# Performance work log

Hardware: AMD Instinct MI355X
Metric: run time of the kernel (lower is better)

Reference implementation:

```python
"""Hybrid decoder trunk: 2 layers of an interleaved + parallel hybrid.

Even layers: one combined input projection feeds two parallel head groups,
  (A) a causal multi-scale pooling mixer (PoolFormer style, windows 2/4/8/16) and
  (B) multi-head latent attention (DeepSeek-V3 style: low-rank q / kv latents,
      decoupled shared rotary key), whose outputs are concatenated into one
      output projection.
Odd layers: a Griffin / Hawk recurrent block (combined projection -> GeLU gate branch
  and x branch -> width-4 causal depthwise conv -> RG-LRU scan), one output projection.
Every layer then cross-attends (4 heads) into 256 memory tokens and applies a dense
SwiGLU FFN. Pre-RMSNorm before every sub-layer, plain residual adds, final RMSNorm.

Inputs:  x (BATCH, SEQ, D_MODEL) f32, mem (BATCH, 256, D_MODEL) f32,
         positions (BATCH, SEQ) int32, plus all weights.
Output:  (BATCH, SEQ, D_MODEL).
"""
import jax, jax.numpy as jnp
from jax import lax

D_MODEL = 1024
BATCH = 2
SEQ = 16384
DEPTH = 2

N_EVEN = (DEPTH + 1) // 2
N_ODD = DEPTH // 2

POOL_DIM = D_MODEL // 2
POOL_WINDOWS = (2, 4, 8, 16)
N_POOL_GROUPS = len(POOL_WINDOWS)
POOL_GROUP_DIM = POOL_DIM // N_POOL_GROUPS

MLA_HEADS = 8
QK_NOPE_DIM = 64
QK_ROPE_DIM = 32
QK_DIM = QK_NOPE_DIM + QK_ROPE_DIM
V_HEAD_DIM = 64
Q_LORA_RANK = 256
KV_LORA_RANK = 128
ROPE_BASE = 10000.0
Q_BLOCK = 128

EVEN_IN_DIM = POOL_DIM + Q_LORA_RANK + KV_LORA_RANK + QK_ROPE_DIM
EVEN_MIX_DIM = POOL_DIM + MLA_HEADS * V_HEAD_DIM

LRU_WIDTH = D_MODEL
LRU_HEADS = 4
LRU_HEAD_DIM = LRU_WIDTH // LRU_HEADS
CONV_WIDTH = 4
LRU_C = 8.0

MEM_TOKENS = 256
MEM_HEADS = 4
MEM_HEAD_DIM = D_MODEL // MEM_HEADS

D_FF = -(-8 * D_MODEL // (3 * 256)) * 256

RMS_EPS = 1e-6
NEG_INF = -1e30


def rms_norm(x, g):
    xf = x.astype(jnp.float32)
    y = xf * lax.rsqrt(jnp.mean(xf * xf, axis=-1, keepdims=True) + RMS_EPS)
    return (y * g).astype(x.dtype)


def rope_tables(positions):
    inv_freq = ROPE_BASE ** (-jnp.arange(0, QK_ROPE_DIM, 2, dtype=jnp.float32) / QK_ROPE_DIM)
    ang = positions.astype(jnp.float32)[..., None] * inv_freq
    return jnp.cos(ang), jnp.sin(ang)


def apply_rope(t, cos, sin):
    t1, t2 = jnp.split(t.astype(jnp.float32), 2, axis=-1)
    out = jnp.concatenate([t1 * cos - t2 * sin, t2 * cos + t1 * sin], axis=-1)
    return out.astype(t.dtype)


def pool_mixer(u, pool_w, pool_scale):
    B, S, _ = u.shape
    ug = u.reshape(B, S, N_POOL_GROUPS, POOL_GROUP_DIM)
    uf = ug.astype(jnp.float32)
    csum = jnp.concatenate([jnp.zeros((B, 1, N_POOL_GROUPS, POOL_GROUP_DIM), jnp.float32),
                            jnp.cumsum(uf, axis=1)], axis=1)
    t = jnp.arange(S)
    means = []
    for g, w in enumerate(POOL_WINDOWS):
        lo = jnp.maximum(t + 1 - w, 0)
        win_sum = csum[:, 1:, g] - csum[:, lo, g]
        cnt = jnp.minimum(t + 1, w).astype(jnp.float32)
        means.append(win_sum / cnt[None, :, None])
    pooled = (jnp.stack(means, axis=2) - uf).astype(u.dtype)
    y = jnp.einsum('bsgc,gcd->bsgd', pooled, pool_w).reshape(B, S, POOL_DIM)
    return y * pool_scale.astype(y.dtype)


def mla_causal_attention(q_nope, q_rope, k_nope, k_rope, v):
    B, S, H, _ = q_nope.shape
    nb = S // Q_BLOCK
    qn = q_nope.reshape(B, nb, Q_BLOCK, H, QK_NOPE_DIM).transpose(1, 0, 2, 3, 4)
    qr = q_rope.reshape(B, nb, Q_BLOCK, H, QK_ROPE_DIM).transpose(1, 0, 2, 3, 4)
    starts = jnp.arange(nb, dtype=jnp.int32) * Q_BLOCK
    kpos = jnp.arange(S, dtype=jnp.int32)
    scale = QK_DIM ** -0.5

    def one_block(args):
        qn_b, qr_b, start = args
        s = (jnp.einsum('bqhd,bkhd->bhqk', qn_b, k_nope).astype(jnp.float32)
             + jnp.einsum('bqhr,bkr->bhqk', qr_b, k_rope).astype(jnp.float32)) * scale
        qpos = start + jnp.arange(Q_BLOCK, dtype=jnp.int32)
        mask = kpos[None, :] <= qpos[:, None]
        s = jnp.where(mask[None, None], s, NEG_INF)
        p = jax.nn.softmax(s, axis=-1).astype(v.dtype)
        return jnp.einsum('bhqk,bkhd->bqhd', p, v)

    out = lax.map(one_block, (qn, qr, starts))
    return out.transpose(1, 0, 2, 3, 4).reshape(B, S, H * V_HEAD_DIM)


def even_mixer(h, cos, sin, w_in, pool_w, pool_scale, q_norm, w_q_up, kv_norm, w_kv_up, w_out):
    B, S, _ = h.shape
    z = h @ w_in
    u, cq, ckv, kr = jnp.split(z, [POOL_DIM, POOL_DIM + Q_LORA_RANK,
                                   POOL_DIM + Q_LORA_RANK + KV_LORA_RANK], axis=-1)
    y_pool = pool_mixer(u, pool_w, pool_scale)
    q = (rms_norm(cq, q_norm) @ w_q_up).reshape(B, S, MLA_HEADS, QK_DIM)
    q_nope, q_rope = jnp.split(q, [QK_NOPE_DIM], axis=-1)
    kv = (rms_norm(ckv, kv_norm) @ w_kv_up).reshape(B, S, MLA_HEADS, QK_NOPE_DIM + V_HEAD_DIM)
    k_nope, v = jnp.split(kv, [QK_NOPE_DIM], axis=-1)
    q_rope = apply_rope(q_rope, cos[:, :, None, :], sin[:, :, None, :])
    k_rope = apply_rope(kr, cos, sin)
    y_att = mla_causal_attention(q_nope, q_rope, k_nope, k_rope, v)
    return jnp.concatenate([y_pool, y_att], axis=-1) @ w_out


def causal_depthwise_conv(xb, conv_w, conv_b):
    y = lax.conv_general_dilated(xb, conv_w[:, None, :].astype(xb.dtype), window_strides=(1,),
                                 padding=((CONV_WIDTH - 1, 0),),
                                 dimension_numbers=('NWC', 'WIO', 'NWC'),
                                 feature_group_count=xb.shape[-1])
    return y + conv_b.astype(y.dtype)


def linear_scan_combine(c1, c2):
    a1, b1 = c1
    a2, b2 = c2
    return a1 * a2, a2 * b1 + b2


def odd_mixer(h, reset, w_in, conv_w, conv_b, w_rgate, b_rgate, w_igate, b_igate, lam, w_out):
    B, S, _ = h.shape
    z = h @ w_in
    gate_branch, xb = jnp.split(z, [LRU_WIDTH], axis=-1)
    xb = causal_depthwise_conv(xb, conv_w, conv_b)
    xg = xb.reshape(B, S, LRU_HEADS, LRU_HEAD_DIM)
    r = jax.nn.sigmoid(jnp.einsum('bshc,hcd->bshd', xg, w_rgate).reshape(B, S, LRU_WIDTH) + b_rgate)
    i = jax.nn.sigmoid(jnp.einsum('bshc,hcd->bshd', xg, w_igate).reshape(B, S, LRU_WIDTH) + b_igate)
    log_a = -LRU_C * r.astype(jnp.float32) * jax.nn.softplus(-lam.astype(jnp.float32))
    a = jnp.exp(log_a)
    mult = jnp.sqrt(jnp.maximum(-jnp.expm1(2.0 * log_a), 0.0))
    a = jnp.where(reset, 0.0, a)
    mult = jnp.where(reset, 1.0, mult)
    b = mult * (i * xb).astype(jnp.float32)
    _, hseq = lax.associative_scan(linear_scan_combine, (a, b), axis=1)
    y = jax.nn.gelu(gate_branch) * hseq.astype(h.dtype)
    return y @ w_out


def mem_cross_attention(h, mem, norm_mem, w_q, w_kv, w_o):
    B, S, _ = h.shape
    m = rms_norm(mem, norm_mem)
    q = (h @ w_q).reshape(B, S, MEM_HEADS, MEM_HEAD_DIM)
    k, v = jnp.split(m @ w_kv, 2, axis=-1)
    k = k.reshape(B, -1, MEM_HEADS, MEM_HEAD_DIM)
    v = v.reshape(B, -1, MEM_HEADS, MEM_HEAD_DIM)
    s = jnp.einsum('bqhd,bkhd->bhqk', q, k).astype(jnp.float32) * (MEM_HEAD_DIM ** -0.5)
    p = jax.nn.softmax(s, axis=-1).astype(v.dtype)
    o = jnp.einsum('bhqk,bkhd->bqhd', p, v).reshape(B, S, D_MODEL)
    return o @ w_o


def swiglu(h, w_gate_up, w_down):
    g, u = jnp.split(h @ w_gate_up, 2, axis=-1)
    return (jax.nn.silu(g) * u) @ w_down


def setup_inputs(seed: int = 0) -> dict:
    key = jax.random.key(seed)
    ks = iter(jax.random.split(key, 48))
    f32 = jnp.float32

    def w(shape, fan_in):
        return jax.random.normal(next(ks), shape, f32) * fan_in ** -0.5

    def gain(shape):
        return 1.0 + 0.02 * jax.random.normal(next(ks), shape, f32)

    def bias(shape):
        return 0.02 * jax.random.normal(next(ks), shape, f32)

    E, O, L = N_EVEN, N_ODD, DEPTH
    x = jax.random.normal(next(ks), (BATCH, SEQ, D_MODEL), f32)
    mem = jax.random.normal(next(ks), (BATCH, MEM_TOKENS, D_MODEL), f32)
    positions = jnp.broadcast_to(jnp.arange(SEQ, dtype=jnp.int32), (BATCH, SEQ))
    a_c = jax.random.uniform(next(ks), (O, LRU_WIDTH), f32, 0.9, 0.999)
    s_l = a_c ** (1.0 / LRU_C)
    lam = jnp.log(s_l) - jnp.log1p(-s_l)
    return {
        "x": x,
        "mem": mem,
        "positions": positions,
        "ev_norm": gain((E, D_MODEL)),
        "ev_w_in": w((E, D_MODEL, EVEN_IN_DIM), D_MODEL),
        "ev_pool_w": w((E, N_POOL_GROUPS, POOL_GROUP_DIM, POOL_GROUP_DIM), POOL_GROUP_DIM),
        "ev_pool_scale": gain((E, POOL_DIM)),
        "ev_q_norm": gain((E, Q_LORA_RANK)),
        "ev_w_q_up": w((E, Q_LORA_RANK, MLA_HEADS * QK_DIM), Q_LORA_RANK),
        "ev_kv_norm": gain((E, KV_LORA_RANK)),
        "ev_w_kv_up": w((E, KV_LORA_RANK, MLA_HEADS * (QK_NOPE_DIM + V_HEAD_DIM)), KV_LORA_RANK),
        "ev_w_out": w((E, EVEN_MIX_DIM, D_MODEL), EVEN_MIX_DIM),
        "od_norm": gain((O, D_MODEL)),
        "od_w_in": w((O, D_MODEL, 2 * LRU_WIDTH), D_MODEL),
        "od_conv_w": w((O, CONV_WIDTH, LRU_WIDTH), CONV_WIDTH),
        "od_conv_b": bias((O, LRU_WIDTH)),
        "od_w_rgate": w((O, LRU_HEADS, LRU_HEAD_DIM, LRU_HEAD_DIM), LRU_HEAD_DIM),
        "od_b_rgate": bias((O, LRU_WIDTH)),
        "od_w_igate": w((O, LRU_HEADS, LRU_HEAD_DIM, LRU_HEAD_DIM), LRU_HEAD_DIM),
        "od_b_igate": bias((O, LRU_WIDTH)),
        "od_lambda": lam,
        "od_w_out": w((O, LRU_WIDTH, D_MODEL), LRU_WIDTH),
        "xa_norm_x": gain((L, D_MODEL)),
        "xa_norm_mem": gain((L, D_MODEL)),
        "xa_w_q": w((L, D_MODEL, D_MODEL), D_MODEL),
        "xa_w_kv": w((L, D_MODEL, 2 * D_MODEL), D_MODEL),
        "xa_w_o": w((L, D_MODEL, D_MODEL), D_MODEL),
        "ffn_norm": gain((L, D_MODEL)),
        "ffn_w_gate_up": w((L, D_MODEL, 2 * D_FF), D_MODEL),
        "ffn_w_down": w((L, D_FF, D_MODEL), D_FF),
        "final_norm": gain((D_MODEL,)),
    }


def reference(x, mem, positions,
              ev_norm, ev_w_in, ev_pool_w, ev_pool_scale, ev_q_norm, ev_w_q_up,
              ev_kv_norm, ev_w_kv_up, ev_w_out,
              od_norm, od_w_in, od_conv_w, od_conv_b, od_w_rgate, od_b_rgate,
              od_w_igate, od_b_igate, od_lambda, od_w_out,
              xa_norm_x, xa_norm_mem, xa_w_q, xa_w_kv, xa_w_o,
              ffn_norm, ffn_w_gate_up, ffn_w_down, final_norm):
    cos, sin = rope_tables(positions)
    reset = (positions == 0)[..., None]
    for layer in range(DEPTH):
        j = layer // 2
        if layer % 2 == 0:
            h = rms_norm(x, ev_norm[j])
            x = x + even_mixer(h, cos, sin, ev_w_in[j], ev_pool_w[j], ev_pool_scale[j],
                               ev_q_norm[j], ev_w_q_up[j], ev_kv_norm[j], ev_w_kv_up[j],
                               ev_w_out[j])
        else:
            h = rms_norm(x, od_norm[j])
            x = x + odd_mixer(h, reset, od_w_in[j], od_conv_w[j], od_conv_b[j],
                              od_w_rgate[j], od_b_rgate[j], od_w_igate[j], od_b_igate[j],
                              od_lambda[j], od_w_out[j])
        x = x + mem_cross_attention(rms_norm(x, xa_norm_x[layer]), mem, xa_norm_mem[layer],
                                    xa_w_q[layer], xa_w_kv[layer], xa_w_o[layer])
        x = x + swiglu(rms_norm(x, ffn_norm[layer]), ffn_w_gate_up[layer], ffn_w_down[layer])
    return rms_norm(x, final_norm)
```

## Files before the change

kernel.hip:

```cpp
#include <hip/hip_runtime.h>
#include <hip/hip_cooperative_groups.h>
#include <cstdio>
#include <cstdint>
namespace cg = cooperative_groups;

#define LAS __attribute__((address_space(3)))
typedef unsigned short bf16;
typedef short bf16x8 __attribute__((ext_vector_type(8)));
typedef short s16x4 __attribute__((ext_vector_type(4)));
typedef float f32x4 __attribute__((ext_vector_type(4)));
typedef float f32x2 __attribute__((ext_vector_type(2)));
typedef float f32x16 __attribute__((ext_vector_type(16)));
typedef unsigned u32x4 __attribute__((ext_vector_type(4)));
typedef unsigned u32x2 __attribute__((ext_vector_type(2)));

constexpr int SEQ = 16384, BATCH = 2, M = BATCH * SEQ, D = 1024;
constexpr int DFF = 2816;
constexpr float RMS_EPS = 1e-6f;
constexpr float LOG2E = 1.4426950408889634f;
constexpr int NTHREADS = 512, NWAVES = 8;
constexpr int RING_BYTES = 131072, LDS_BYTES = 147456, EPI_OFF = RING_BYTES;

typedef __bf16 bf16x2_t __attribute__((ext_vector_type(2)));
__device__ __forceinline__ unsigned pk2(float lo, float hi) { f32x2 v = {lo, hi}; bf16x2_t b = __builtin_convertvector(v, bf16x2_t); return __builtin_bit_cast(unsigned, b); }
// ... 137 lines not shown
        LDS_WAIT(); __builtin_amdgcn_s_barrier(); asm volatile("" ::: "memory");
#pragma unroll
        for (int ai = 0; ai < 2; ++ai)
#pragma unroll
            for (int m = 0; m < 4; ++m) { const int rl = ai * HALF + wr * 64 + m * 16 + fr; const f32x4 mm = *(LAS f32x4*)(RM + rl * 4);
                const float mx = fmaxf(fmaxf(mm[0], mm[1]), fmaxf(mm[2], mm[3])); float s = 0.f;
#pragma unroll
                for (int bj = 0; bj < 2; ++bj)
#pragma unroll
                    for (int n = 0; n < 2; ++n) { f32x4 x = acc[ai][bj][m][n]; x[0] = ex2(x[0] - mx); x[1] = ex2(x[1] - mx); x[2] = ex2(x[2] - mx); x[3] = ex2(x[3] - mx); acc[ai][bj][m][n] = x; s += (x[0] + x[1]) + (x[2] + x[3]); }
                s += __shfl_xor(s, 16); s += __shfl_xor(s, 32);
                if (fq == 0) RS[rl * 4 + wc] = s; }
        LDS_WAIT(); __builtin_amdgcn_s_barrier(); asm volatile("" ::: "memory");
#pragma unroll
        for (int ai = 0; ai < 2; ++ai)
#pragma unroll
            for (int m = 0; m < 4; ++m) { const int rl = ai * HALF + wr * 64 + m * 16 + fr; const f32x4 ss = *(LAS f32x4*)(RS + rl * 4);
                const float inv = rcp((ss[0] + ss[1]) + (ss[2] + ss[3])); bf16* rp = E.O + (size_t)(u.pm * BM + rl) * E.ldc + colp;
#pragma unroll
                for (int bj = 0; bj < 2; ++bj) st8(rp + bj * HALF, acc[ai][bj][m][0] * inv, acc[ai][bj][m][1] * inv); }
    } break;
    case E_SWIGLU: {
        const int colh = u.pn * HALF + wc * 32 + 8 * fq;
#pragma unroll
        for (int ai = 0; ai < 2; ++ai)
#pragma unroll
            for (int m = 0; m < 4; ++m) { const size_t row = (size_t)(rowb + ai * HALF + m * 16); const float rs = rsqrtf(E.vec0[row] * (1.f / D) + RMS_EPS); f32x4 o[2];
#pragma unroll
                for (int n = 0; n < 2; ++n) { const f32x4 g = acc[ai][0][m][n] * rs, uu = acc[ai][1][m][n] * rs;
#pragma unroll
                    for (int e = 0; e < 4; ++e) o[n][e] = g[e] * sigmoidf_(g[e]) * uu[e]; }
                st8(E.O + row * DFF + colh, o[0], o[1]); }
    } break;
    case E_ODIN: {
        const bool isg = u.pn < 4;
#pragma unroll
        for (int ai = 0; ai < 2; ++ai)
#pragma unroll
            for (int m = 0; m < 4; ++m) { const size_t row = (size_t)(rowb + ai * HALF + m * 16); const float rs = rsqrtf(E.vec0[row] * (1.f / D) + RMS_EPS);
                bf16* rp = (isg ? E.O + row * D + colp : E.O2 + row * D + (colp - D));
#pragma unroll
                for (int bj = 0; bj < 2; ++bj) { f32x4 v0 = acc[ai][bj][m][0] * rs, v1 = acc[ai][bj][m][1] * rs;
                    if (isg) {
#pragma unroll
                        for (int e = 0; e < 4; ++e) { v0[e] = gelu_tanh(v0[e]); v1[e] = gelu_tanh(v1[e]); } }
                    st8(rp + bj * HALF, v0, v1); } }
    } break;
    case E_GATE: {
        const int c = (u.pn >> 1) * 256 + (u.pn & 1) * HALF + wc * 32 + 8 * fq;
        f32x4 br[2], bi[2], sp[2];
#pragma unroll
        for (int n = 0; n < 2; ++n) { br[n] = *(const f32x4*)(E.vec0 + c + 4 * n); bi[n] = *(const f32x4*)(E.vec1 + c + 4 * n); sp[n] = *(const f32x4*)(E.vec2 + c + 4 * n); }
#pragma unroll
        for (int ai = 0; ai < 2; ++ai)
#pragma unroll
            for (int m = 0; m < 4; ++m) { const size_t row = (size_t)(rowb + ai * HALF + m * 16); const bool rst = E.pos[row] == 0;
                const u32x4 xw = *(const u32x4*)(E.xb + row * D + c); const float xv[8] = {bflo(xw.x), bfhi(xw.x), bflo(xw.y), bfhi(xw.y), bflo(xw.z), bfhi(xw.z), bflo(xw.w), bfhi(xw.w)};
                f32x4 av[2], bv[2];
#pragma unroll
                for (int n = 0; n < 2; ++n) { const f32x4 pr = acc[ai][0][m][n] + br[n], pi = acc[ai][1][m][n] + bi[n];
#pragma unroll
                    for (int e = 0; e < 4; ++e) { const float r = sigmoidf_(pr[e]), ig = sigmoidf_(pi[e]); const float la = -sp[n][e] * r; float a = ex2(la * LOG2E);
                        const float x2 = 2.0f * la; const float om = (x2 > -0.01f) ? -(x2 + x2 * x2 * (0.5f + x2 * (1.0f / 6.0f))) : 1.0f - ex2(x2 * LOG2E);
                        float mult = sqrtf(fmaxf(om, 0.f)); if (rst) { a = 0.f; mult = 1.f; }
                        av[n][e] = a; bv[n][e] = mult * (ig * xv[4 * n + e]); } }
                *(f32x4*)(E.aout + row * D + c) = av[0]; *(f32x4*)(E.aout + row * D + c + 4) = av[1]; st8(E.O + row * D + c, bv[0], bv[1]); }
    } break;
    case E_VT: {
#pragma unroll
        for (int ai = 0; ai < 2; ++ai)
#pragma unroll
            for (int m = 0; m < 4; ++m) { const size_t row = (size_t)(rowb + ai * HALF + m * 16);
#pragma unroll
                for (int bj = 0; bj < 2; ++bj) { const int col = colp + bj * HALF, b16 = col & ~15, hf = (col >> 3) & 1; bf16* rp = E.O + row * E.ldc + b16 + 4 * hf;
                    st4(rp, acc[ai][bj][m][0]); st4(rp + 8, acc[ai][bj][m][1]); } }
    } break;
    default: break;
    }
}

__device__ __forceinline__ void gemm_phase(LAS unsigned char* lds, const Gemm g, const StaticOrder& S, const Epi& E, const int tid) {
    const int wid = __builtin_amdgcn_readfirstlane(tid >> 6), lane = tid & 63, wr = wid >> 2, wc = wid & 3, fr = lane & 15, fq = lane >> 4;
    const int K = g.K, nt = K / BK;
    unsigned voffA, voffB;
    { int R, C; stage_rc(tid * 16, R, C); const bool perm = (E.mode != E_EVIN) && (E.mode != E_QROPE);
      const int rho = R & 31, Rb = perm ? ((R & ~31) + 8 * ((rho & 15) >> 2) + 4 * (rho >> 4) + (rho & 3)) : R;
      voffA = (unsigned)(R * g.lda + C) * 2u; voffB = (unsigned)(Rb * g.ldb + C) * 2u; }
    const size_t q64A = (size_t)64 * g.lda * 2, q64B = (size_t)64 * g.ldb * 2;
    const size_t kstep = (size_t)(BK * 2);
    const size_t hstepA = (size_t)HALF * g.lda * 2, hstepB = (size_t)HALF * g.ldb * 2;
    const unsigned ldsw = (unsigned)wid * 1024u;
    const int aoff = lds_byte(wr * 64 + fr, fq * 8), boff = lds_byte(wc * 32 + fr, fq * 8);
#define PG8_ABASE(u) ((const char*)g.A + ((size_t)(u).pm * g.a_pm_off + (size_t)((u).pn >> g.a_pn_shift) * g.a_pn_off) * 2)
#define PG8_BBASE(u) ((const char*)g.Bt + ((size_t)(u).pn * g.b_pn_off + (size_t)((u).pm / g.b_pm_div) * g.b_pm_off) * 2)
#define PG8_SA(b, h) (((b) * 2 + (h)) * HTB)
#define PG8_SB(b, h) ((4 + (b) * 2 + (h)) * HTB)
#define PG8_Q64(v) PG8_Q64_##v
#define PG8_Q64_voffA q64A
#define PG8_Q64_voffB q64B
#define PG8_STAGE(bufoff, gbase, voff) do { \
        __builtin_amdgcn_global_load_lds((const unsigned*)((const char*)(gbase) + (voff)), (LAS unsigned*)(lds + (bufoff) + ldsw), 16, 0, 0); \
        __builtin_amdgcn_global_load_lds((const unsigned*)((const char*)(gbase) + PG8_Q64(voff) + (voff)), (LAS unsigned*)(lds + (bufoff) + ldsw + 8192), 16, 0, 0); } while (0)
#define PG8_LDA(dst, b, h) do { _Pragma("unroll") for (int m = 0; m < 4; ++m) _Pragma("unroll") for (int k = 0; k < 2; ++k) dst[m][k] = *(const LAS bf16x8*)(lds + PG8_SA(b, h) + aoff + m * 2048 + k * 1024); } while (0)
#define PG8_LDB(dst, b, h) do { _Pragma("unroll") for (int n = 0; n < 2; ++n) _Pragma("unroll") for (int k = 0; k < 2; ++k) dst[n][k] = *(const LAS bf16x8*)(lds + PG8_SB(b, h) + boff + n * 2048 + k * 1024); } while (0)
#define PG8_MMA(ai, bj, At, Bt) do { __builtin_amdgcn_s_setprio(1); _Pragma("unroll") for (int m = 0; m < 4; ++m) _Pragma("unroll") for (int n = 0; n < 2; ++n) _Pragma("unroll") for (int k = 0; k < 2; ++k) \
        acc[ai][bj][m][n] = __builtin_amdgcn_mfma_f32_16x16x32_bf16(Bt[n][k], At[m][k], acc[ai][bj][m][n], 0, 0, 0); __builtin_amdgcn_s_setprio(0); } while (0)
#define PG8_WAIT_V(n) asm volatile("s_waitcnt vmcnt(" #n ")" ::: "memory")
#define PG8_WAIT_L(n) asm volatile("s_waitcnt lgkmcnt(" #n ")" ::: "memory")
#define PG8_BAR __builtin_amdgcn_s_barrier()
#define PG8_SCHED __builtin_amdgcn_sched_barrier(0)
    Unit cur, nxt; int ui = 0;
    if (!S.next(0, cur)) return;
    f32x4 acc[2][2][4][2];
#pragma unroll
    for (int a = 0; a < 2; ++a)
#pragma unroll
        for (int b = 0; b < 2; ++b)
#pragma unroll
            for (int m = 0; m < 4; ++m)
// ... 135 lines not shown
#pragma unroll
                for (int r = 0; r < 16; ++r) { p0[r] -= d; p1[r] -= d; negm[r] = -mrun; }
            }
            float rs0 = 0.f, rs1 = 0.f;
#pragma unroll
            for (int r = 0; r < 16; ++r) { p0[r] = ex2(p0[r]); p1[r] = ex2(p1[r]); rs0 += p0[r]; asm volatile("" : "+v"(rs0)); rs1 += p1[r]; asm volatile("" : "+v"(rs1)); }
            lrun += rs0 + rs1;
            u32x4 pw[4];
#pragma unroll
            for (int j = 0; j < 4; ++j) { pw[0][j] = pk2(p0[2 * j], p0[2 * j + 1]); pw[1][j] = pk2(p0[8 + 2 * j], p0[8 + 2 * j + 1]); pw[2][j] = pk2(p1[2 * j], p1[2 * j + 1]); pw[3][j] = pk2(p1[8 + 2 * j], p1[8 + 2 * j + 1]); }
#pragma unroll
            for (int s = 0; s < 4; ++s) { const bf16x8 pf = __builtin_bit_cast(bf16x8, pw[s]);
                o0 = __builtin_amdgcn_mfma_f32_32x32x16_bf16(vf0[s], pf, o0, 0, 0, 0); o1 = __builtin_amdgcn_mfma_f32_32x32x16_bf16(vf1[s], pf, o1, 0, 0, 0); }
        }
        ATT_BAR();
    }
    if (wid < 4) ATT_BAR();
#undef ATT_DMA
    float ltot; { auto rr = __builtin_amdgcn_permlane32_swap(__float_as_uint(lrun), __float_as_uint(lrun), false, false); ltot = __uint_as_float(rr[0]) + __uint_as_float(rr[1]); }
    const float inv = rcp(ltot);
    bf16* op = OUT + (rowbase + qrow) * 1024 + h * 64 + 4 * hi;
#pragma unroll
    for (int g = 0; g < 4; ++g) {
        u32x2 w0, w1; w0.x = pk2(o0[4 * g] * inv, o0[4 * g + 1] * inv); w0.y = pk2(o0[4 * g + 2] * inv, o0[4 * g + 3] * inv);
        w1.x = pk2(o1[4 * g] * inv, o1[4 * g + 1] * inv); w1.y = pk2(o1[4 * g + 2] * inv, o1[4 * g + 3] * inv);
        *(u32x2*)(op + 8 * g) = w0; *(u32x2*)(op + 32 + 8 * g) = w1; }
    asm volatile("s_waitcnt vmcnt(0)" ::: "memory");
}
}

constexpr size_t MiB = 1u << 20;
constexpr size_t WS_BAR = 32 * 1024;
constexpr size_t WS_SP8 = 0;
constexpr size_t WS_CA = 64 * 1024, WS_CB = WS_CA + 256 * 1024 * 4;
constexpr size_t WS_SSQ = 2 * MiB + 128 * 1024;
constexpr size_t WS_COS = 3 * MiB, WS_SIN = 5 * MiB;
constexpr size_t WS_MN = 7 * MiB;
constexpr size_t WS_MK = 9 * MiB;
constexpr size_t WS_MVT = 11 * MiB;
constexpr size_t WS_W = 13 * MiB;
constexpr size_t W_EVIN = WS_W, W_POOL = W_EVIN + 2 * MiB, W_QUP = W_POOL + MiB, W_KN = W_QUP + MiB, W_V = W_KN + MiB / 4, W_EVOUT = W_KN + MiB;
constexpr size_t W_ODIN = W_EVOUT + 2 * MiB, W_GATE = W_ODIN + 4 * MiB, W_ODOUT = W_GATE + MiB, W_XAQ = W_ODOUT + 2 * MiB  , W_XAKV = W_XAQ + 4 * MiB  ;
constexpr size_t W_XAO = W_XAKV + 8 * MiB  , W_FFN1 = W_XAO + 4 * MiB  , W_FFN2 = W_FFN1 + 22 * MiB  , W_END = W_FFN2 + 11 * MiB;
static_assert(W_END <= 80 * MiB, "weights");
constexpr size_t WS_XN = 80 * MiB;
constexpr size_t WS_MIX = 144 * MiB;
constexpr size_t WS_H = 208 * MiB;
constexpr size_t WS_U = 208 * MiB, WS_CQ = 240 * MiB, WS_CKV = 256 * MiB, WS_KR = 264 * MiB, WS_POOLED = 266 * MiB, WS_CQN = 298 * MiB, WS_CKVN = 314 * MiB, WS_Q = 322 * MiB;
constexpr size_t WS_KN = 384 * MiB, WS_VT = 416 * MiB;
constexpr size_t WS_XQ = 208 * MiB, WS_P = 272 * MiB;
constexpr size_t WS_GB = 208 * MiB, WS_XBP = 272 * MiB, WS_B = 272 * MiB, WS_A = 336 * MiB;
constexpr size_t WS_WPP = 470 * MiB;
constexpr size_t WS_WQK = 478 * MiB;
constexpr size_t WS_NEED = 488 * MiB;

struct Args {
    const float* x; const float* mem; const int* pos;
    const float *ev_norm, *ev_w_in, *ev_pool_w, *ev_pool_scale, *ev_q_norm, *ev_w_q_up, *ev_kv_norm, *ev_w_kv_up, *ev_w_out;
    const float *od_norm, *od_w_in, *od_conv_w, *od_conv_b, *od_w_rgate, *od_b_rgate, *od_w_igate, *od_b_igate, *od_lambda, *od_w_out;
    const float *xa_norm_x, *xa_norm_mem, *xa_w_q, *xa_w_kv, *xa_w_o, *ffn_norm, *ffn_w_gate_up, *ffn_w_down, *final_norm;
    float* out; unsigned char* ws; int ph_lo, ph_hi;
};

template <class RM> __device__ __forceinline__ void tr_matrix(const float* W, int K, int N, int ldd, RM rowptr, LAS float* scr, int gw, int NGW, int lane, int& rot, const float* kg = nullptr) {
    const int nblk = N / 32, nit = (K / 64) * nblk;
    int it = (gw - (rot % NGW) + NGW) % NGW;
    rot += nit;
    float r[32];
    const int lrow = lane >> 5, lcol = lane & 31;
    if (it < nit) { const float* src = W + (size_t)(64 * (it / nblk) + lrow) * N + 32 * (it % nblk) + lcol;
#pragma unroll
        for (int i = 0; i < 32; ++i) r[i] = src[(size_t)(2 * i) * N]; }
    for (; it < nit; it += NGW) {
        const int k0 = 64 * (it / nblk), n0 = 32 * (it % nblk);
#pragma unroll
        for (int i = 0; i < 32; ++i) scr[(2 * i + lrow) * 33 + lcol] = r[i];
        LDS_WAIT(); asm volatile("" ::: "memory");
        const int itn = it + NGW;
        if (itn < nit) { const float* src = W + (size_t)(64 * (itn / nblk) + lrow) * N + 32 * (itn % nblk) + lcol;
#pragma unroll
            for (int i = 0; i < 32; ++i) r[i] = src[(size_t)(2 * i) * N]; }
        const int c = lane & 7; bf16* dst = rowptr(n0);
        f32x4 g0 = (f32x4){1.f, 1.f, 1.f, 1.f}, g1 = g0;
        if (kg) { g0 = *(const f32x4*)(kg + k0 + 8 * c); g1 = *(const f32x4*)(kg + k0 + 8 * c + 4); }
#pragma unroll
        for (int j = 0; j < 4; ++j) { const int n = (lane >> 3) + 8 * j; const LAS float* s = scr + (8 * c) * 33 + n;
            u32x4 o; o.x = pk2(s[0 * 33] * g0[0], s[1 * 33] * g0[1]); o.y = pk2(s[2 * 33] * g0[2], s[3 * 33] * g0[3]); o.z = pk2(s[4 * 33] * g1[0], s[5 * 33] * g1[1]); o.w = pk2(s[6 * 33] * g1[2], s[7 * 33] * g1[3]);
            *(u32x4*)(dst + (size_t)n * ldd + k0 + 8 * c) = o; }
        LDS_WAIT(); asm volatile("" ::: "memory");
    }
}
__device__ __forceinline__ void rms_row_bf16(const float* xrow, const float* g, bf16* orow, int lane) {
    const f32x4* xr = (const f32x4*)xrow + lane; const f32x4* gr = (const f32x4*)g + lane;
    f32x4 v[4]; float s = 0.f;
#pragma unroll
    for (int j = 0; j < 4; ++j) { v[j] = xr[64 * j]; s += (v[j][0] * v[j][0] + v[j][1] * v[j][1]) + (v[j][2] * v[j][2] + v[j][3] * v[j][3]); }
    const float rstd = rsqrtf(wave_sum(s) * (1.f / D) + RMS_EPS);
#pragma unroll
    for (int j = 0; j < 4; ++j) { const f32x4 o = v[j] * rstd * gr[64 * j]; u32x2 w; w.x = pk2(o[0], o[1]); w.y = pk2(o[2], o[3]); *(u32x2*)(orow + 4 * lane + 256 * j) = w; }
}
__device__ __forceinline__ void norm_pass(const float* X, const float* g, bf16* XN, int gw, int NGW, int lane) {
    for (int m = gw; m < M; m += NGW) rms_row_bf16(X + (size_t)m * D, g, XN + (size_t)m * D, lane);
}

__device__ __forceinline__ int fresh_tid(int wave) { int l; asm volatile("v_mbcnt_lo_u32_b32 %0, -1, 0\n\tv_mbcnt_hi_u32_b32 %0, -1, %0" : "=v"(l)); return wave * 64 + l; }
#define XB_TMO      128
#define XB_XCNT(j)  (256  + 64 * (j))
// ... 173 lines not shown
        { Gemm g = pg8::mk(WSP(bf16, WS_CQN), WSP(bf16, W_QUP), M, 768, 256); StaticOrder S; S.init(M, 768, G, bx);
          Epi E{}; E.mode = pg8::E_QROPE; E.O = WSP(bf16, WS_Q); E.scale = 0.10206207261596577f * LOG2E; E.cosT = cosT; E.sinT = sinT; pg8::gemm_phase(lds, g, S, E, fresh_tid(wave)); }
        { Gemm g = pg8::mk(WSP(bf16, WS_CKVN), WSP(bf16, W_KN), M, 512, 128); StaticOrder S; S.init(M, 512, G, bx);
          Epi E{}; E.mode = pg8::E_PLAIN; E.O = WSP(bf16, WS_KN); E.ldc = 512; E.scale = 1.f; pg8::gemm_phase(lds, g, S, E, fresh_tid(wave)); }
        { Gemm g = pg8::mk(WSP(bf16, W_V), WSP(bf16, WS_CKVN), 512, M, 128); StaticOrder S; S.init(512, M, G, bx);
          Epi E{}; E.mode = pg8::E_VT; E.O = WSP(bf16, WS_VT); E.ldc = M; pg8::gemm_phase(lds, g, S, E, fresh_tid(wave)); }
        { Gemm g = pg8::mk(WSP(bf16, WS_POOLED), WSP(bf16, W_POOL), M, 512, 256); g.lda = 512; g.a_pm_off = 256L * 512; g.a_pn_off = 256; StaticOrder S; S.init(M, 512, G, bx);
          Epi E{}; E.mode = pg8::E_POOL; E.O = MIX; E.ldc = 1024; E.vec0 = a.ev_pool_scale; pg8::gemm_phase(lds, g, S, E, fresh_tid(wave)); }
        { const int idx = bx >> 2;
          if (idx < 16) { const int l = idx >> 3, b = (idx >> 2) & 1, h = idx & 3;
            Gemm g = pg8::mk(WSP(bf16, W_XAO + l * 2 * MiB) + h * 256, WSP(bf16, WS_MVT) + (size_t)l * 512 * D + (size_t)b * 256 * D + h * 256, 1024, 256, 256); g.lda = 1024; g.a_pm_off = 256L * 1024; g.ldb = 1024;
            StaticOrder S; S.init(1024, 256, G, bx & 3);
            Epi E{}; E.mode = pg8::E_PLAIN; E.O = WSP(bf16, WS_WPP) + (size_t)(l * 2 + b) * 1024 * 1024 + h * 256; E.ldc = 1024; E.scale = 1.f; pg8::gemm_phase(lds, g, S, E, fresh_tid(wave)); }
          else if (idx < 32) { const int i2 = idx - 16, l = i2 >> 3, b = (i2 >> 2) & 1, h = i2 & 3;
            Gemm g = pg8::mk(WSP(bf16, WS_MK) + (size_t)l * 512 * D + (size_t)b * 256 * D + h * 256, WSP(bf16, W_XAQ + l * 2 * MiB) + h * 256, 256, 1024, 256); g.lda = 1024; g.ldb = 1024; g.b_pn_off = 256L * 1024;
            StaticOrder S; S.init(256, 1024, G, bx & 3);
            Epi E{}; E.mode = pg8::E_PLAIN; E.O = WSP(bf16, WS_WQK) + (size_t)(l * 2 + b) * 1024 * 1024 + (size_t)h * 256 * 1024; E.ldc = 1024; E.scale = 1.f; pg8::gemm_phase(lds, g, S, E, fresh_tid(wave)); } }
    }
    PHASE_END

    PHASE_BEGIN
    {
        for (int vw = vcu; vw < 256; vw += G) { const int bh = vw >> 4, s = vw & 15;
#pragma unroll 1
            for (int i = 0; i < 4; ++i) { const int qb = (i == 0) ? 63 - s : (i == 1) ? s : (i == 2) ? 32 + s : 31 - s;
                size_t z0 = 0; asm volatile("" : "+s"(z0)); unsigned char* w2 = ws + z0;
                att::attn_unit(bh >> 3, bh & 7, qb, (const bf16*)(w2 + WS_Q), (const bf16*)(w2 + WS_KN), (const bf16*)(w2 + WS_KR), (const bf16*)(w2 + WS_VT), (bf16*)(w2 + WS_MIX) + 512, lds, fresh_tid(wave)); } }
    }
    PHASE_END

    PHASE_BEGIN
    { Gemm g = pg8::mk(MIX, WSP(bf16, W_EVOUT), M, 1024, 1024); StaticOrder S; S.init(M, 1024, G, bx);
      Epi E{}; E.mode = pg8::E_RES; E.base = a.x; E.out = outp; E.O = XN; E.aout = WSP(float, WS_SSQ); pg8::gemm_phase(lds, g, S, E, fresh_tid(wave)); }
    PHASE_END

#pragma unroll 1
    for (int l = 0; l < 2; ++l) {
        if (l == 1) {
            PHASE_BEGIN
            { Gemm g = pg8::mk(XN, WSP(bf16, W_ODIN), M, 2048, 1024); StaticOrder S; S.init(M, 2048, G, bx);
              Epi E{}; E.mode = pg8::E_ODIN; E.O = WSP(bf16, WS_GB); E.O2 = WSP(bf16, WS_XBP); E.vec0 = WSP(float, WS_SSQ) + 2 * (size_t)M; pg8::gemm_phase(lds, g, S, E, fresh_tid(wave)); }
            PHASE_END
            PHASE_BEGIN
            {
                const bf16* XBP = WSP(bf16, WS_XBP); bf16* XB = XN;
                const int half = gw & 1; const int c0 = half * 512 + 8 * lane;
                float wv[4][8], bias[8];
#pragma unroll
                for (int j = 0; j < 4; ++j)
#pragma unroll
                    for (int e = 0; e < 8; ++e) wv[j][e] = a.od_conv_w[j * 1024 + c0 + e];
#pragma unroll
                for (int e = 0; e < 8; ++e) bias[e] = a.od_conv_b[c0 + e];
                for (int row = gw >> 1; row < M; row += NGW >> 1) { const int s = row & (SEQ - 1); float acc[8];
#pragma unroll
                    for (int e = 0; e < 8; ++e) acc[e] = bias[e];
#pragma unroll
                    for (int j = 0; j < 4; ++j) { if (s - 3 + j >= 0) { const u32x4 v = *(const u32x4*)(XBP + (size_t)(row - 3 + j) * D + c0);
                        acc[0] += wv[j][0] * bflo(v.x); acc[1] += wv[j][1] * bfhi(v.x); acc[2] += wv[j][2] * bflo(v.y); acc[3] += wv[j][3] * bfhi(v.y);
                        acc[4] += wv[j][4] * bflo(v.z); acc[5] += wv[j][5] * bfhi(v.z); acc[6] += wv[j][6] * bflo(v.w); acc[7] += wv[j][7] * bfhi(v.w); } }
                    u32x4 o; o.x = pk2(acc[0], acc[1]); o.y = pk2(acc[2], acc[3]); o.z = pk2(acc[4], acc[5]); o.w = pk2(acc[6], acc[7]);
                    *(u32x4*)(XB + (size_t)row * D + c0) = o; }
            }
            PHASE_END
            PHASE_BEGIN
            { Gemm g = pg8::mk(XN, WSP(bf16, W_GATE), M, 2048, 256); g.lda = 1024; g.a_pm_off = 256L * 1024; g.a_pn_off = 256; g.a_pn_shift = 1; StaticOrder S; S.init(M, 2048, G, bx);
              Epi E{}; E.mode = pg8::E_GATE; E.O = WSP(bf16, WS_B); E.aout = WSP(float, WS_A); E.vec0 = a.od_b_rgate; E.vec1 = a.od_b_igate; E.vec2 = WSP(float, WS_SP8); E.pos = a.pos; E.xb = XN;
              pg8::gemm_phase(lds, g, S, E, fresh_tid(wave)); }
            PHASE_END
            PHASE_BEGIN
            {
                const float* A_ = WSP(float, WS_A); const bf16* B_ = WSP(bf16, WS_B);
                for (int it = vcu; it < 256; it += G) { const size_t r0 = (size_t)it * 128; const int c = 2 * tid;
                    float A0 = 1.f, A1 = 1.f, B0 = 0.f, B1 = 0.f;
#pragma unroll 8
                    for (int t = 0; t < 128; ++t) { const f32x2 av = *(const f32x2*)(A_ + (r0 + t) * D + c); const unsigned bw = *(const unsigned*)(B_ + (r0 + t) * D + c);
                        B0 = av[0] * B0 + bflo(bw); B1 = av[1] * B1 + bfhi(bw); A0 *= av[0]; A1 *= av[1]; }
                    *(f32x2*)(WSP(float, WS_CA) + (size_t)it * D + c) = (f32x2){A0, A1}; *(f32x2*)(WSP(float, WS_CB) + (size_t)it * D + c) = (f32x2){B0, B1}; }
            }
            PHASE_END
            PHASE_BEGIN
            {
                const float* A_ = WSP(float, WS_A); const bf16* B_ = WSP(bf16, WS_B); const bf16* GB = WSP(bf16, WS_GB);
                for (int it = vcu; it < 256; it += G) { const size_t r0 = (size_t)it * 128; const int c = 2 * tid; const int j = it & 127, it0 = it - j;
                    float h0 = 0.f, h1 = 0.f;
#pragma unroll 8
                    for (int jj = 0; jj < j; ++jj) { const f32x2 ca = *(const f32x2*)(WSP(float, WS_CA) + (size_t)(it0 + jj) * D + c), cb = *(const f32x2*)(WSP(float, WS_CB) + (size_t)(it0 + jj) * D + c);
                        h0 = ca[0] * h0 + cb[0]; h1 = ca[1] * h1 + cb[1]; }
#pragma unroll 8
                    for (int t = 0; t < 128; ++t) { const f32x2 av = *(const f32x2*)(A_ + (r0 + t) * D + c); const unsigned bw = *(const unsigned*)(B_ + (r0 + t) * D + c); const unsigned gv = *(const unsigned*)(GB + (r0 + t) * D + c);
                        h0 = av[0] * h0 + bflo(bw); h1 = av[1] * h1 + bfhi(bw);
                        *(unsigned*)(MIX + (r0 + t) * D + c) = pk2(bflo(gv) * h0, bfhi(gv) * h1); }
                }
            }
            PHASE_END
            PHASE_BEGIN
            { Gemm g = pg8::mk(MIX, WSP(bf16, W_ODOUT), M, 1024, 1024); StaticOrder S; S.init(M, 1024, G, bx);
              Epi E{}; E.mode = pg8::E_RES; E.base = outp; E.out = outp; E.O = XN; E.aout = WSP(float, WS_SSQ) + 3 * (size_t)M; pg8::gemm_phase(lds, g, S, E, fresh_tid(wave)); }
            PHASE_END
        }
        PHASE_BEGIN
        { Gemm g = pg8::mk(XN, WSP(bf16, WS_WQK) + (size_t)l * 2 * 1024 * 1024, M, 1024, 1024); g.b_pm_div = 64; g.b_pm_off = 1024L * 1024; StaticOrder S; S.init(M, 1024, G, bx);
          Epi E{}; E.mode = pg8::E_SOFTMAX; E.O = WSP(bf16, WS_P); E.ldc = 1024; E.scale = 0.0625f * LOG2E; E.vec0 = WSP(float, WS_SSQ) + (size_t)(3 * l) * M; pg8::gemm_phase(lds, g, S, E, fresh_tid(wave)); }
        PHASE_END
        PHASE_BEGIN
        { Gemm g = pg8::mk(WSP(bf16, WS_P), WSP(bf16, WS_WPP) + (size_t)l * 2 * 1024 * 1024, M, 1024, 1024); g.b_pm_div = 64; g.b_pm_off = 1024L * 1024; StaticOrder S; S.init(M, 1024, G, bx);
          Epi E{}; E.mode = pg8::E_RES; E.base = outp; E.out = outp; E.O = XN; E.aout = WSP(float, WS_SSQ) + (size_t)(3 * l + 1) * M; pg8::gemm_phase(lds, g, S, E, fresh_tid(wave)); }
        PHASE_END
        PHASE_BEGIN
        { Gemm g = pg8::mk(XN, WSP(bf16, W_FFN1 + l * 11 * MiB), M, 2 * DFF, 1024); StaticOrder S; S.init(M, 2 * DFF, G, bx);
          Epi E{}; E.mode = pg8::E_SWIGLU; E.O = WSP(bf16, WS_H); E.vec0 = WSP(float, WS_SSQ) + (size_t)(3 * l + 1) * M; pg8::gemm_phase(lds, g, S, E, fresh_tid(wave)); }
        PHASE_END
        PHASE_BEGIN
        { Gemm g = pg8::mk(WSP(bf16, WS_H), WSP(bf16, W_FFN2) + (size_t)l * (1024 * DFF), M, 1024, DFF); StaticOrder S; S.init(M, 1024, G, bx);
          Epi E{}; E.mode = pg8::E_RES; E.base = outp; E.out = outp; E.O = (l == 0) ? XN : nullptr; E.aout = WSP(float, WS_SSQ) + (size_t)(l == 0 ? 2 : 5) * M; pg8::gemm_phase(lds, g, S, E, fresh_tid(wave)); }
        PHASE_END
    }

    PHASE_BEGIN
    {
        const f32x4* gr = (const f32x4*)a.final_norm + lane; const float* ssq = WSP(float, WS_SSQ) + 5 * (size_t)M;
        for (int m = gw; m < M; m += NGW) { f32x4* xr = (f32x4*)(outp + (size_t)m * D) + lane; const float rstd = rsqrtf(ssq[m] * (1.f / D) + RMS_EPS);
#pragma unroll
            for (int j = 0; j < 4; ++j) xr[64 * j] = xr[64 * j] * rstd * gr[64 * j]; }
    }
    PHASE_END
    }
}
#undef a
constexpr int N_PHASES = 6 + 6 + 8 + 1;

#ifndef MK_N_LAUNCHES
#define MK_N_LAUNCHES 1
#endif
extern "C" void kernel_launch(void* const* d_in, const int* in_sizes, int n_in, void* d_out, int out_size, void* d_ws, size_t ws_size, hipStream_t stream) {
    static int grid = 0;
    if (grid == 0) {
        if (n_in != 31 || ws_size < WS_NEED) { fprintf(stderr, "kernel_launch: unexpected n_in %d or ws_size %zu\n", n_in, ws_size); grid = -1; return; }
        int dev = 0, cus = 0, per_cu = 0;
        hipGetDevice(&dev); hipDeviceGetAttribute(&cus, hipDeviceAttributeMultiprocessorCount, dev);
        if (hipFuncSetAttribute((const void*)hybrid_fwd, hipFuncAttributeMaxDynamicSharedMemorySize, LDS_BYTES) != hipSuccess) { fprintf(stderr, "kernel_launch: hipFuncSetAttribute failed\n"); grid = -1; return; }
        hipOccupancyMaxActiveBlocksPerMultiprocessor(&per_cu, (const void*)hybrid_fwd, NTHREADS, LDS_BYTES);
        (void)hipGetLastError();
        if (per_cu < 1) per_cu = 1;
        grid = cus * 1;
        if (grid > 256) grid = 256;
    }
    if (grid < 0) return;
    Args a{};
    const float* const* f = (const float* const*)d_in;
    a.x = f[0]; a.mem = f[1]; a.pos = (const int*)d_in[2];
    a.ev_norm = f[3]; a.ev_w_in = f[4]; a.ev_pool_w = f[5]; a.ev_pool_scale = f[6]; a.ev_q_norm = f[7]; a.ev_w_q_up = f[8]; a.ev_kv_norm = f[9]; a.ev_w_kv_up = f[10]; a.ev_w_out = f[11];
    a.od_norm = f[12]; a.od_w_in = f[13]; a.od_conv_w = f[14]; a.od_conv_b = f[15]; a.od_w_rgate = f[16]; a.od_b_rgate = f[17]; a.od_w_igate = f[18]; a.od_b_igate = f[19]; a.od_lambda = f[20]; a.od_w_out = f[21];
    a.xa_norm_x = f[22]; a.xa_norm_mem = f[23]; a.xa_w_q = f[24]; a.xa_w_kv = f[25]; a.xa_w_o = f[26]; a.ffn_norm = f[27]; a.ffn_w_gate_up = f[28]; a.ffn_w_down = f[29]; a.final_norm = f[30];
    a.out = (float*)d_out; a.ws = (unsigned char*)d_ws;
#if MK_N_LAUNCHES == 1
    if (hipMemsetAsync((unsigned char*)d_ws + WS_BAR, 0, 16384, stream) != hipSuccess) { fprintf(stderr, "kernel_launch: memset failed\n"); return; }
    a.ph_lo = 0; a.ph_hi = N_PHASES;
    void* args[] = {&a};
    hipError_t e = hipLaunchCooperativeKernel((const void*)hybrid_fwd, dim3(grid), dim3(NTHREADS), args, LDS_BYTES, stream);
    if (e != hipSuccess) fprintf(stderr, "kernel_launch: cooperative launch failed: %s (grid %d)\n", hipGetErrorString(e), grid);
#else
    for (int p = 0; p < N_PHASES; ++p) { a.ph_lo = p; a.ph_hi = p + 1; hipLaunchKernelGGL(hybrid_fwd, dim3(grid), dim3(NTHREADS), LDS_BYTES, stream, a); }
#endif
}
```

Measured before the change: 3.387 ms.

## Batch loads in gate epilogue, conv, LRU scan and final norm phases

Several memory-bound phases are restructured to issue more independent loads before use. The gate epilogue prefetches the x and position values for its four rows before computing. The depthwise conv now gives each wave a contiguous row range and keeps the three previous rows in registers, so each input row is loaded once instead of four times. The RG-LRU chunk scan splits each 128-row chunk into four 32-row sub-chunks per thread group, widens each thread to eight columns, and combines the sub-chunk carries through LDS and new workspace buffers. The final norm batches four rows of loads per iteration. The cost is extra workspace, extra block barriers in the scan, and more register pressure.

```diff
diff --git a/kernel.hip b/kernel.hip
--- a/kernel.hip
+++ b/kernel.hip
@@ -213,10 +213,13 @@
 #pragma unroll
         for (int n = 0; n < 2; ++n) { br[n] = *(const f32x4*)(E.vec0 + c + 4 * n); bi[n] = *(const f32x4*)(E.vec1 + c + 4 * n); sp[n] = *(const f32x4*)(E.vec2 + c + 4 * n); }
 #pragma unroll
-        for (int ai = 0; ai < 2; ++ai)
-#pragma unroll
-            for (int m = 0; m < 4; ++m) { const size_t row = (size_t)(rowb + ai * HALF + m * 16); const bool rst = E.pos[row] == 0;
-                const u32x4 xw = *(const u32x4*)(E.xb + row * D + c); const float xv[8] = {bflo(xw.x), bfhi(xw.x), bflo(xw.y), bfhi(xw.y), bflo(xw.z), bfhi(xw.z), bflo(xw.w), bfhi(xw.w)};
+        for (int ai = 0; ai < 2; ++ai) {
+            u32x4 xws[4]; int pss[4];
+#pragma unroll
+            for (int m = 0; m < 4; ++m) { const size_t row = (size_t)(rowb + ai * HALF + m * 16); xws[m] = *(const u32x4*)(E.xb + row * D + c); pss[m] = E.pos[row]; }
+#pragma unroll
+            for (int m = 0; m < 4; ++m) { const size_t row = (size_t)(rowb + ai * HALF + m * 16); const bool rst = pss[m] == 0;
+                const u32x4 xw = xws[m]; const float xv[8] = {bflo(xw.x), bfhi(xw.x), bflo(xw.y), bfhi(xw.y), bflo(xw.z), bfhi(xw.z), bflo(xw.w), bfhi(xw.w)};
                 f32x4 av[2], bv[2];
 #pragma unroll
                 for (int n = 0; n < 2; ++n) { const f32x4 pr = acc[ai][0][m][n] + br[n], pi = acc[ai][1][m][n] + bi[n];
@@ -226,6 +229,7 @@
                         float mult = sqrtf(fmaxf(om, 0.f)); if (rst) { a = 0.f; mult = 1.f; }
                         av[n][e] = a; bv[n][e] = mult * (ig * xv[4 * n + e]); } }
                 *(f32x4*)(E.aout + row * D + c) = av[0]; *(f32x4*)(E.aout + row * D + c + 4) = av[1]; st8(E.O + row * D + c, bv[0], bv[1]); }
+            asm volatile("" ::: "memory"); }
     } break;
     case E_VT: {
 #pragma unroll
@@ -467,7 +471,8 @@
 constexpr size_t WS_GB = 208 * MiB, WS_XBP = 272 * MiB, WS_B = 272 * MiB, WS_A = 336 * MiB;
 constexpr size_t WS_WPP = 470 * MiB;
 constexpr size_t WS_WQK = 478 * MiB;
-constexpr size_t WS_NEED = 488 * MiB;
+constexpr size_t WS_SA = 488 * MiB, WS_SB = 492 * MiB;
+constexpr size_t WS_NEED = 496 * MiB;
 
 struct Args {
     const float* x; const float* mem; const int* pos;
@@ -747,15 +752,31 @@
                     for (int e = 0; e < 8; ++e) wv[j][e] = a.od_conv_w[j * 1024 + c0 + e];
 #pragma unroll
                 for (int e = 0; e < 8; ++e) bias[e] = a.od_conv_b[c0 + e];
-                for (int row = gw >> 1; row < M; row += NGW >> 1) { const int s = row & (SEQ - 1); float acc[8];
-#pragma unroll
-                    for (int e = 0; e < 8; ++e) acc[e] = bias[e];
-#pragma unroll
-                    for (int j = 0; j < 4; ++j) { if (s - 3 + j >= 0) { const u32x4 v = *(const u32x4*)(XBP + (size_t)(row - 3 + j) * D + c0);
-                        acc[0] += wv[j][0] * bflo(v.x); acc[1] += wv[j][1] * bfhi(v.x); acc[2] += wv[j][2] * bflo(v.y); acc[3] += wv[j][3] * bfhi(v.y);
-                        acc[4] += wv[j][4] * bflo(v.z); acc[5] += wv[j][5] * bfhi(v.z); acc[6] += wv[j][6] * bflo(v.w); acc[7] += wv[j][7] * bfhi(v.w); } }
-                    u32x4 o; o.x = pk2(acc[0], acc[1]); o.y = pk2(acc[2], acc[3]); o.z = pk2(acc[4], acc[5]); o.w = pk2(acc[6], acc[7]);
-                    *(u32x4*)(XB + (size_t)row * D + c0) = o; }
+                const int NW2 = NGW >> 1, RPW = (M + NW2 - 1) / NW2, r0 = (gw >> 1) * RPW, r1 = (r0 + RPW < M) ? r0 + RPW : M;
+                float h1[8], h2[8], h3[8];
+#pragma unroll
+                for (int e = 0; e < 8; ++e) { h1[e] = 0.f; h2[e] = 0.f; h3[e] = 0.f; }
+                if (r0 < M) { const int s0 = r0 & (SEQ - 1);
+                    if (s0 >= 1) { const u32x4 v = *(const u32x4*)(XBP + (size_t)(r0 - 1) * D + c0); h1[0] = bflo(v.x); h1[1] = bfhi(v.x); h1[2] = bflo(v.y); h1[3] = bfhi(v.y); h1[4] = bflo(v.z); h1[5] = bfhi(v.z); h1[6] = bflo(v.w); h1[7] = bfhi(v.w); }
+                    if (s0 >= 2) { const u32x4 v = *(const u32x4*)(XBP + (size_t)(r0 - 2) * D + c0); h2[0] = bflo(v.x); h2[1] = bfhi(v.x); h2[2] = bflo(v.y); h2[3] = bfhi(v.y); h2[4] = bflo(v.z); h2[5] = bfhi(v.z); h2[6] = bflo(v.w); h2[7] = bfhi(v.w); }
+                    if (s0 >= 3) { const u32x4 v = *(const u32x4*)(XBP + (size_t)(r0 - 3) * D + c0); h3[0] = bflo(v.x); h3[1] = bfhi(v.x); h3[2] = bflo(v.y); h3[3] = bfhi(v.y); h3[4] = bflo(v.z); h3[5] = bfhi(v.z); h3[6] = bflo(v.w); h3[7] = bfhi(v.w); } }
+                for (int rb = r0; rb < r1; rb += 8) {
+                    u32x4 vv[8];
+#pragma unroll
+                    for (int q = 0; q < 8; ++q) { const int row = (rb + q < r1) ? rb + q : r1 - 1; vv[q] = *(const u32x4*)(XBP + (size_t)row * D + c0); }
+#pragma unroll
+                    for (int q = 0; q < 8; ++q) { const int row = rb + q;
+                        if (row < r1) {
+                            if ((row & (SEQ - 1)) == 0) {
+#pragma unroll
+                                for (int e = 0; e < 8; ++e) { h1[e] = 0.f; h2[e] = 0.f; h3[e] = 0.f; } }
+                            const float cur[8] = {bflo(vv[q].x), bfhi(vv[q].x), bflo(vv[q].y), bfhi(vv[q].y), bflo(vv[q].z), bfhi(vv[q].z), bflo(vv[q].w), bfhi(vv[q].w)};
+                            float acc[8];
+#pragma unroll
+                            for (int e = 0; e < 8; ++e) { acc[e] = bias[e] + wv[0][e] * h3[e] + wv[1][e] * h2[e] + wv[2][e] * h1[e] + wv[3][e] * cur[e]; h3[e] = h2[e]; h2[e] = h1[e]; h1[e] = cur[e]; }
+                            u32x4 o; o.x = pk2(acc[0], acc[1]); o.y = pk2(acc[2], acc[3]); o.z = pk2(acc[4], acc[5]); o.w = pk2(acc[6], acc[7]);
+                            *(u32x4*)(XB + (size_t)row * D + c0) = o; } }
+                }
             }
             PHASE_END
             PHASE_BEGIN
@@ -766,26 +787,62 @@
             PHASE_BEGIN
             {
                 const float* A_ = WSP(float, WS_A); const bf16* B_ = WSP(bf16, WS_B);
-                for (int it = vcu; it < 256; it += G) { const size_t r0 = (size_t)it * 128; const int c = 2 * tid;
-                    float A0 = 1.f, A1 = 1.f, B0 = 0.f, B1 = 0.f;
+                const int grp = tid >> 7, c = 8 * (tid & 127);
+                LAS float* X = (LAS float*)lds;
+                for (int it = vcu; it < 256; it += G) { const size_t r0 = (size_t)it * 128 + 32 * grp;
+                    float A[8], B[8];
+#pragma unroll
+                    for (int e = 0; e < 8; ++e) { A[e] = 1.f; B[e] = 0.f; }
 #pragma unroll 8
-                    for (int t = 0; t < 128; ++t) { const f32x2 av = *(const f32x2*)(A_ + (r0 + t) * D + c); const unsigned bw = *(const unsigned*)(B_ + (r0 + t) * D + c);
-                        B0 = av[0] * B0 + bflo(bw); B1 = av[1] * B1 + bfhi(bw); A0 *= av[0]; A1 *= av[1]; }
-                    *(f32x2*)(WSP(float, WS_CA) + (size_t)it * D + c) = (f32x2){A0, A1}; *(f32x2*)(WSP(float, WS_CB) + (size_t)it * D + c) = (f32x2){B0, B1}; }
+                    for (int t = 0; t < 32; ++t) { const f32x4 a0 = *(const f32x4*)(A_ + (r0 + t) * D + c), a1 = *(const f32x4*)(A_ + (r0 + t) * D + c + 4); const u32x4 bw = *(const u32x4*)(B_ + (r0 + t) * D + c);
+                        const float av[8] = {a0[0], a0[1], a0[2], a0[3], a1[0], a1[1], a1[2], a1[3]}; const float bv[8] = {bflo(bw.x), bfhi(bw.x), bflo(bw.y), bfhi(bw.y), bflo(bw.z), bfhi(bw.z), bflo(bw.w), bfhi(bw.w)};
+#pragma unroll
+                        for (int e = 0; e < 8; ++e) { B[e] = av[e] * B[e] + bv[e]; A[e] *= av[e]; } }
+                    float* sa = WSP(float, WS_SA) + ((size_t)it * 4 + grp) * D + c; float* sb = WSP(float, WS_SB) + ((size_t)it * 4 + grp) * D + c;
+                    *(f32x4*)sa = (f32x4){A[0], A[1], A[2], A[3]}; *(f32x4*)(sa + 4) = (f32x4){A[4], A[5], A[6], A[7]};
+                    *(f32x4*)sb = (f32x4){B[0], B[1], B[2], B[3]}; *(f32x4*)(sb + 4) = (f32x4){B[4], B[5], B[6], B[7]};
+                    LAS float* xp = X + (grp * 128 + (tid & 127)) * 16;
+#pragma unroll
+                    for (int e = 0; e < 8; ++e) { xp[e] = A[e]; xp[8 + e] = B[e]; }
+                    __syncthreads();
+                    if (grp == 0) { float CA_[8], CB_[8];
+#pragma unroll
+                        for (int e = 0; e < 8; ++e) { CA_[e] = A[e]; CB_[e] = B[e]; }
+#pragma unroll
+                        for (int g2 = 1; g2 < 4; ++g2) { const LAS float* yp = X + (g2 * 128 + tid) * 16;
+#pragma unroll
+                            for (int e = 0; e < 8; ++e) { const float a2 = yp[e], b2 = yp[8 + e]; CB_[e] = a2 * CB_[e] + b2; CA_[e] *= a2; } }
+                        float* ca = WSP(float, WS_CA) + (size_t)it * D + c; float* cb = WSP(float, WS_CB) + (size_t)it * D + c;
+                        *(f32x4*)ca = (f32x4){CA_[0], CA_[1], CA_[2], CA_[3]}; *(f32x4*)(ca + 4) = (f32x4){CA_[4], CA_[5], CA_[6], CA_[7]};
+                        *(f32x4*)cb = (f32x4){CB_[0], CB_[1], CB_[2], CB_[3]}; *(f32x4*)(cb + 4) = (f32x4){CB_[4], CB_[5], CB_[6], CB_[7]}; }
+                    __syncthreads(); }
             }
             PHASE_END
             PHASE_BEGIN
             {
                 const float* A_ = WSP(float, WS_A); const bf16* B_ = WSP(bf16, WS_B); const bf16* GB = WSP(bf16, WS_GB);
-                for (int it = vcu; it < 256; it += G) { const size_t r0 = (size_t)it * 128; const int c = 2 * tid; const int j = it & 127, it0 = it - j;
-                    float h0 = 0.f, h1 = 0.f;
+                const int grp = tid >> 7, c = 8 * (tid & 127);
+                for (int it = vcu; it < 256; it += G) { const size_t r0 = (size_t)it * 128 + 32 * grp; const int j = it & 127, it0 = it - j;
+                    float h[8];
+#pragma unroll
+                    for (int e = 0; e < 8; ++e) h[e] = 0.f;
+#pragma unroll 4
+                    for (int jj = 0; jj < j; ++jj) { const float* ca = WSP(float, WS_CA) + (size_t)(it0 + jj) * D + c; const float* cb = WSP(float, WS_CB) + (size_t)(it0 + jj) * D + c;
+                        const f32x4 a0 = *(const f32x4*)ca, a1 = *(const f32x4*)(ca + 4), b0 = *(const f32x4*)cb, b1 = *(const f32x4*)(cb + 4);
+#pragma unroll
+                        for (int e = 0; e < 4; ++e) { h[e] = a0[e] * h[e] + b0[e]; h[4 + e] = a1[e] * h[4 + e] + b1[e]; } }
+                    for (int g2 = 0; g2 < grp; ++g2) { const float* sa = WSP(float, WS_SA) + ((size_t)it * 4 + g2) * D + c; const float* sb = WSP(float, WS_SB) + ((size_t)it * 4 + g2) * D + c;
+                        const f32x4 a0 = *(const f32x4*)sa, a1 = *(const f32x4*)(sa + 4), b0 = *(const f32x4*)sb, b1 = *(const f32x4*)(sb + 4);
+#pragma unroll
+                        for (int e = 0; e < 4; ++e) { h[e] = a0[e] * h[e] + b0[e]; h[4 + e] = a1[e] * h[4 + e] + b1[e]; } }
 #pragma unroll 8
-                    for (int jj = 0; jj < j; ++jj) { const f32x2 ca = *(const f32x2*)(WSP(float, WS_CA) + (size_t)(it0 + jj) * D + c), cb = *(const f32x2*)(WSP(float, WS_CB) + (size_t)(it0 + jj) * D + c);
-                        h0 = ca[0] * h0 + cb[0]; h1 = ca[1] * h1 + cb[1]; }
-#pragma unroll 8
-                    for (int t = 0; t < 128; ++t) { const f32x2 av = *(const f32x2*)(A_ + (r0 + t) * D + c); const unsigned bw = *(const unsigned*)(B_ + (r0 + t) * D + c); const unsigned gv = *(const unsigned*)(GB + (r0 + t) * D + c);
-                        h0 = av[0] * h0 + bflo(bw); h1 = av[1] * h1 + bfhi(bw);
-                        *(unsigned*)(MIX + (r0 + t) * D + c) = pk2(bflo(gv) * h0, bfhi(gv) * h1); }
+                    for (int t = 0; t < 32; ++t) { const f32x4 a0 = *(const f32x4*)(A_ + (r0 + t) * D + c), a1 = *(const f32x4*)(A_ + (r0 + t) * D + c + 4); const u32x4 bw = *(const u32x4*)(B_ + (r0 + t) * D + c), gv = *(const u32x4*)(GB + (r0 + t) * D + c);
+                        const float av[8] = {a0[0], a0[1], a0[2], a0[3], a1[0], a1[1], a1[2], a1[3]}; const float bv[8] = {bflo(bw.x), bfhi(bw.x), bflo(bw.y), bfhi(bw.y), bflo(bw.z), bfhi(bw.z), bflo(bw.w), bfhi(bw.w)};
+                        const float gg[8] = {bflo(gv.x), bfhi(gv.x), bflo(gv.y), bfhi(gv.y), bflo(gv.z), bfhi(gv.z), bflo(gv.w), bfhi(gv.w)};
+#pragma unroll
+                        for (int e = 0; e < 8; ++e) h[e] = av[e] * h[e] + bv[e];
+                        u32x4 o; o.x = pk2(gg[0] * h[0], gg[1] * h[1]); o.y = pk2(gg[2] * h[2], gg[3] * h[3]); o.z = pk2(gg[4] * h[4], gg[5] * h[5]); o.w = pk2(gg[6] * h[6], gg[7] * h[7]);
+                        *(u32x4*)(MIX + (r0 + t) * D + c) = o; }
                 }
             }
             PHASE_END
@@ -815,9 +872,24 @@
     PHASE_BEGIN
     {
         const f32x4* gr = (const f32x4*)a.final_norm + lane; const float* ssq = WSP(float, WS_SSQ) + 5 * (size_t)M;
-        for (int m = gw; m < M; m += NGW) { f32x4* xr = (f32x4*)(outp + (size_t)m * D) + lane; const float rstd = rsqrtf(ssq[m] * (1.f / D) + RMS_EPS);
-#pragma unroll
-            for (int j = 0; j < 4; ++j) xr[64 * j] = xr[64 * j] * rstd * gr[64 * j]; }
+        f32x4 gg[4];
+#pragma unroll
+        for (int j = 0; j < 4; ++j) gg[j] = gr[64 * j];
+        int m = gw;
+        for (; m + 3 * NGW < M; m += 4 * NGW) {
+            f32x4 v[4][4]; float rs[4];
+#pragma unroll
+            for (int q = 0; q < 4; ++q) { const f32x4* xr = (const f32x4*)(outp + (size_t)(m + q * NGW) * D) + lane; rs[q] = ssq[m + q * NGW];
+#pragma unroll
+                for (int j = 0; j < 4; ++j) v[q][j] = xr[64 * j]; }
+#pragma unroll
+            for (int q = 0; q < 4; ++q) { f32x4* xr = (f32x4*)(outp + (size_t)(m + q * NGW) * D) + lane; const float rstd = rsqrtf(rs[q] * (1.f / D) + RMS_EPS);
+#pragma unroll
+                for (int j = 0; j < 4; ++j) xr[64 * j] = v[q][j] * rstd * gg[j]; }
+        }
+        for (; m < M; m += NGW) { f32x4* xr = (f32x4*)(outp + (size_t)m * D) + lane; const float rstd = rsqrtf(ssq[m] * (1.f / D) + RMS_EPS);
+#pragma unroll
+            for (int j = 0; j < 4; ++j) xr[64 * j] = xr[64 * j] * rstd * gg[j]; }
     }
     PHASE_END
     }
```

Result: faster. 3.310 ms (-2.3%).
